# Performance work log

Hardware: AMD Instinct MI355X
Metric: run time of the kernel (lower is better)

## Reference

```python
"""Hybrid parallel-head-group block for a flow-matching / diffusion generator over latent tokens.

One trunk layer (DEPTH of them) followed by a final RMSNorm. Each layer:
  adaLN: (shift1, scale1, gate1, shift2, scale2, gate2) = SiLU(c) @ W_mod + b_mod (latents),
         and SiLU(c_ctx) @ W_mod + b_mod (context tokens, same weights).
  mixing sub-layer: h = RMSNorm(x) * (1 + scale1) + shift1; p = h @ W_in, whose columns are
    partitioned as [q | k | v | g] for the retention head group and [B | C | h] for the
    short-conv channel group. Retention: 8 heads, 2D rotary on latent q/k, per-head learned
    exponential decay, chunkwise-recurrent form, one scan per direction (own decay per
    direction), directions summed, per-head RMS norm, SiLU(g) output gate. Short conv:
    B * conv3(C * h), depthwise width-3 centred along grid rows. Both group outputs are
    concatenated and mapped by one W_out; x += gate1 * out.
  channel sub-layer: h = RMSNorm(x) * (1 + scale2) + shift2; [a | b] = h @ W_up;
    a = depthwise width-3 centred conv along grid columns (+bias); x += gate2 * (SiLU(a) * b) @ W_down.
  Context tokens (un-noised prefix) use the same weights, read only context tokens; latent
  retention scans start from the final context state of the same direction; convolutions
  treat context and latent as separate sequences.
Inputs: x (BATCH, SEQ, D_MODEL), c (BATCH, D_MODEL), ctx (BATCH, CTX_LEN, D_MODEL), c_ctx (D_MODEL,),
  per-layer weights stacked over DEPTH. Output: (BATCH, SEQ, D_MODEL) latent stream.
"""
import jax, jax.numpy as jnp
from jax import lax
import numpy as np

D_MODEL = 2048
BATCH = 2
SEQ = 8192
DEPTH = 1

GRID_W = 64
CTX_LEN = 256
MIX_WIDTH = D_MODEL
RET_WIDTH = MIX_WIDTH // 2
RET_HEADS = 8
RET_HEAD_DIM = RET_WIDTH // RET_HEADS
CONV_CH = MIX_WIDTH - RET_WIDTH
CONV_TAPS = 3
IN_WIDTH = 4 * RET_WIDTH + 3 * CONV_CH
D_FF = ((8 * D_MODEL // 3 + 255) // 256) * 256
CHUNK = 128
ROPE_THETA = 10000.0
EPS = 1e-6
N_MOD = 6


def rms_norm(x, gain):
    xf = x.astype(jnp.float32)
    y = xf * lax.rsqrt(jnp.mean(xf * xf, axis=-1, keepdims=True) + EPS)
    return (y * gain.astype(jnp.float32)).astype(x.dtype)


def modulate(h, shift, scale):
    return h * (1 + scale) + shift


def split_heads(t):
    b, n, _ = t.shape
    return t.reshape(b, n, RET_HEADS, RET_HEAD_DIM).transpose(0, 2, 1, 3)


def merge_heads(t):
    b, h, n, d = t.shape
    return t.transpose(0, 2, 1, 3).reshape(b, n, h * d)


def head_rms_norm(o):
    of = o.astype(jnp.float32)
    return (of * lax.rsqrt(jnp.mean(of * of, axis=-1, keepdims=True) + EPS)).astype(o.dtype)


def rope1d(x, pos):
    d = x.shape[-1]
    half = d // 2
    freqs = ROPE_THETA ** (-jnp.arange(0, d, 2, dtype=jnp.float32) / d)
    ang = pos[:, None] * freqs[None, :]
    cos = jnp.cos(ang).astype(x.dtype)
    sin = jnp.sin(ang).astype(x.dtype)
    x1, x2 = x[..., :half], x[..., half:]
    return jnp.concatenate([x1 * cos - x2 * sin, x1 * sin + x2 * cos], axis=-1)


def rope2d(x, row, col):
    half = x.shape[-1] // 2
    return jnp.concatenate([rope1d(x[..., :half], row), rope1d(x[..., half:], col)], axis=-1)


def conv3_along(x, w, axis):
    n = x.shape[axis]
    pad = [(0, 0)] * x.ndim
    pad[axis] = (1, 1)
    xp = jnp.pad(x, pad)
    taps = [lax.slice_in_dim(xp, i, i + n, axis=axis) for i in range(CONV_TAPS)]
    return taps[0] * w[0] + taps[1] * w[1] + taps[2] * w[2]


def dwconv3(x, w, rows, vertical):
    if rows is None:
        return conv3_along(x, w, 1)
    b, n, ch = x.shape
    xg = x.reshape(b, rows, GRID_W, ch)
    return conv3_along(xg, w, 1 if vertical else 2).reshape(b, n, ch)


def retention_dir(q, k, v, log_gamma, s0, strict):
    '''Chunkwise-recurrent retention in one scan direction.
    o_i = sum_{j<=i (j<i if strict)} gamma^(i-j) (q_i.k_j) v_j + gamma^(i+1) q_i S0.
    q, k (B,H,N,Dk); v (B,H,N,Dv); log_gamma (H,); s0 (B,H,Dk,Dv). Returns (o, final state).'''
    b, h, n, dk = q.shape
    dv = v.shape[-1]
    nc = n // CHUNK
    dt = q.dtype
    qc = q.reshape(b, h, nc, CHUNK, dk)
    kc = k.reshape(b, h, nc, CHUNK, dk)
    vc = v.reshape(b, h, nc, CHUNK, dv)
    idx = jnp.arange(CHUNK, dtype=jnp.float32)
    rel = idx[:, None] - idx[None, :]
    mask = (rel > 0) if strict else (rel >= 0)
    lg = log_gamma[:, None, None]
    dmat = jnp.where(mask[None], jnp.exp(lg * jnp.maximum(rel, 0.0)[None]), 0.0).astype(dt)
    scores = jnp.einsum('bhnid,bhnjd->bhnij', qc, kc) * dmat[None, :, None]
    inner = jnp.einsum('bhnij,bhnje->bhnie', scores, vc)
    k_decay = jnp.exp(log_gamma[:, None] * (CHUNK - 1.0 - idx)[None]).astype(dt)
    kv = jnp.einsum('bhnjd,hj,bhnje->nbhde', kc, k_decay, vc)
    chunk_decay = jnp.exp(log_gamma * CHUNK).astype(dt)[None, :, None, None]

    def step(s, kv_n):
        return chunk_decay * s + kv_n, s

    s_final, s_prev = lax.scan(step, s0, kv)
    q_decay = jnp.exp(log_gamma[:, None] * (idx + 1.0)[None]).astype(dt)
    cross = jnp.einsum('bhnid,nbhde->bhnie', qc, s_prev) * q_decay[None, :, None, :, None]
    return (inner + cross).reshape(b, h, n, dv), s_final


def context_final_state(k, v, log_gamma, reverse):
    l = k.shape[2]
    t = jnp.arange(l, dtype=jnp.float32)
    expo = t if reverse else (l - 1.0 - t)
    w = jnp.exp(log_gamma[:, None] * expo[None]).astype(k.dtype)
    return jnp.einsum('bhtd,ht,bhte->bhde', k, w, v)


def token_mixers(p, s0_f, s0_b, log_gf, log_gb, conv_w, w_out, rows, grid_pos):
    r, cc = RET_WIDTH, CONV_CH
    q = split_heads(p[..., 0:r])
    k = split_heads(p[..., r:2 * r])
    v = split_heads(p[..., 2 * r:3 * r])
    g = p[..., 3 * r:4 * r]
    bg = p[..., 4 * r:4 * r + cc]
    cg = p[..., 4 * r + cc:4 * r + 2 * cc]
    hv = p[..., 4 * r + 2 * cc:4 * r + 3 * cc]
    if grid_pos is not None:
        q = rope2d(q, grid_pos[0], grid_pos[1])
        k = rope2d(k, grid_pos[0], grid_pos[1])
    k = k * (RET_HEAD_DIM ** -0.5)
    o_f, s_f = retention_dir(q, k, v, log_gf, s0_f, False)
    o_b_rev, s_b = retention_dir(jnp.flip(q, 2), jnp.flip(k, 2), jnp.flip(v, 2), log_gb, s0_b, True)
    o = head_rms_norm(o_f + jnp.flip(o_b_rev, 2))
    ret = merge_heads(o) * jax.nn.silu(g)
    conv = bg * dwconv3(cg * hv, conv_w, rows, vertical=False)
    mix = jnp.concatenate([ret, conv], axis=-1) @ w_out
    return mix, s_f, s_b


def conv_ffn(h, w_up, conv_w, conv_b, w_down, rows):
    u = h @ w_up
    a, b = u[..., :D_FF], u[..., D_FF:]
    a = dwconv3(a, conv_w, rows, vertical=True) + conv_b
    return (jax.nn.silu(a) * b) @ w_down


def setup_inputs(seed: int = 0) -> dict:
    key = jax.random.key(seed)
    ks = jax.random.split(key, 20)
    f32 = jnp.float32

    def nrm(k, shape, scale):
        return jax.random.normal(k, shape, f32) * scale

    decay_logit = jnp.asarray(np.log(2.0 ** (5 + np.arange(RET_HEADS)) - 1.0).astype(np.float32))
    return {
        'x': nrm(ks[0], (BATCH, SEQ, D_MODEL), 1.0),
        'c': nrm(ks[1], (BATCH, D_MODEL), 1.0),
        'ctx': nrm(ks[2], (BATCH, CTX_LEN, D_MODEL), 1.0),
        'c_ctx': nrm(ks[3], (D_MODEL,), 1.0),
        'w_mod': nrm(ks[4], (DEPTH, D_MODEL, N_MOD * D_MODEL), D_MODEL ** -0.5),
        'b_mod': nrm(ks[5], (DEPTH, N_MOD * D_MODEL), 0.01),
        'norm1_g': 1.0 + nrm(ks[6], (DEPTH, D_MODEL), 0.02),
        'w_in': nrm(ks[7], (DEPTH, D_MODEL, IN_WIDTH), D_MODEL ** -0.5),
        'ret_decay_fwd': decay_logit[None] + nrm(ks[8], (DEPTH, RET_HEADS), 0.1),
        'ret_decay_bwd': decay_logit[None] + nrm(ks[9], (DEPTH, RET_HEADS), 0.1),
        'conv_w': nrm(ks[10], (DEPTH, CONV_TAPS, CONV_CH), CONV_TAPS ** -0.5),
        'w_out': nrm(ks[11], (DEPTH, MIX_WIDTH, D_MODEL), MIX_WIDTH ** -0.5),
        'norm2_g': 1.0 + nrm(ks[12], (DEPTH, D_MODEL), 0.02),
        'w_up': nrm(ks[13], (DEPTH, D_MODEL, 2 * D_FF), D_MODEL ** -0.5),
        'ffn_conv_w': nrm(ks[14], (DEPTH, CONV_TAPS, D_FF), CONV_TAPS ** -0.5),
        'ffn_conv_b': nrm(ks[15], (DEPTH, D_FF), 0.01),
        'w_down': nrm(ks[16], (DEPTH, D_FF, D_MODEL), D_FF ** -0.5),
        'final_g': 1.0 + nrm(ks[17], (D_MODEL,), 0.02),
    }


def reference(x, c, ctx, c_ctx, w_mod, b_mod, norm1_g, w_in, ret_decay_fwd, ret_decay_bwd,
              conv_w, w_out, norm2_g, w_up, ffn_conv_w, ffn_conv_b, w_down, final_g):
    b, n, _ = x.shape
    rows = n // GRID_W
    pos = jnp.arange(n, dtype=jnp.int32)
    grid_pos = ((pos // GRID_W).astype(jnp.float32), (pos % GRID_W).astype(jnp.float32))
    r = RET_WIDTH

    for layer in range(DEPTH):
        last = layer == DEPTH - 1
        mod = (jax.nn.silu(c) @ w_mod[layer] + b_mod[layer])[:, None, :]
        mod_c = jax.nn.silu(c_ctx) @ w_mod[layer] + b_mod[layer]
        sh1, sc1, g1, sh2, sc2, g2 = jnp.split(mod, N_MOD, axis=-1)
        csh1, csc1, cg1, csh2, csc2, cg2 = jnp.split(mod_c, N_MOD, axis=-1)
        log_gf = jax.nn.log_sigmoid(ret_decay_fwd[layer].astype(jnp.float32))
        log_gb = jax.nn.log_sigmoid(ret_decay_bwd[layer].astype(jnp.float32))

        hc = modulate(rms_norm(ctx, norm1_g[layer]), csh1, csc1)
        if last:
            pc = hc @ w_in[layer][:, r:3 * r]
            kc = split_heads(pc[..., :r]) * (RET_HEAD_DIM ** -0.5)
            vc = split_heads(pc[..., r:])
            s_f = context_final_state(kc, vc, log_gf, reverse=False)
            s_b = context_final_state(kc, vc, log_gb, reverse=True)
        else:
            zeros = jnp.zeros((b, RET_HEADS, RET_HEAD_DIM, RET_HEAD_DIM), hc.dtype)
            mix_c, s_f, s_b = token_mixers(hc @ w_in[layer], zeros, zeros, log_gf, log_gb,
                                           conv_w[layer], w_out[layer], None, None)
            ctx_mid = ctx + cg1 * mix_c
            hc2 = modulate(rms_norm(ctx_mid, norm2_g[layer]), csh2, csc2)
            ctx_next = ctx_mid + cg2 * conv_ffn(hc2, w_up[layer], ffn_conv_w[layer],
                                                ffn_conv_b[layer], w_down[layer], None)

        h = modulate(rms_norm(x, norm1_g[layer]), sh1, sc1)
        mix, _, _ = token_mixers(h @ w_in[layer], s_f, s_b, log_gf, log_gb,
                                 conv_w[layer], w_out[layer], rows, grid_pos)
        x = x + g1 * mix
        h2 = modulate(rms_norm(x, norm2_g[layer]), sh2, sc2)
        x = x + g2 * conv_ffn(h2, w_up[layer], ffn_conv_w[layer], ffn_conv_b[layer],
                              w_down[layer], rows)
        if not last:
            ctx = ctx_next

    return rms_norm(x, final_g)
```

## Files before the change

kernel.hip:

```cpp
#include <hip/hip_runtime.h>
#include <cstdio>
#include <cstdint>

#ifndef ONE_LAUNCH
#define ONE_LAUNCH 1
#endif

namespace pg8 {
#define PG8_LAS __attribute__((address_space(3)))
typedef unsigned short bf16_t;
typedef short bf16x8 __attribute__((ext_vector_type(8)));
typedef float f32x4 __attribute__((ext_vector_type(4)));
typedef unsigned u32x4 __attribute__((ext_vector_type(4)));
constexpr int BM = 256, BK = 64, HALF = 128, HTB = HALF * BK * 2, STAGE_BYTES = 8 * HTB, NXCD = 8, WGM = 8;

__host__ __device__ __forceinline__ int lds_byte(int r, int c) { const int st = (r >> 4) * 2 + (c >> 5), rr = r & 15, cc = c & 31, ob = rr * 64 + cc * 2; return st * 1024 + (ob ^ (((ob >> 9) & 1) << 5)); }
__host__ __device__ __forceinline__ void stage_rc(int b, int& R, int& C) { const int st = b / 1024, sb = b % 1024, swz = sb ^ (((sb >> 9) & 1) << 5); R = (st >> 1) * 16 + swz / 64; C = (st & 1) * 32 + (swz % 64) / 2; }
__host__ __device__ __forceinline__ int perm32(int rho) { const int n = rho >> 4, i = rho & 15; return 8 * (i >> 2) + 4 * n + (i & 3); }

struct Unit { int pm, pn; };
struct Gemm { const bf16_t* A; const bf16_t* Bt; int M, N, K; };

struct StaticOrder {
    int nM, nN, nwg, G, c;
// ... 53 lines not shown
        for (int bj = 0; bj < 2; ++bj)
#pragma unroll
            for (int n = 0; n < 2; ++n) gv[bj][n] = *(const f32x4*)(gp + bj * HALF + n * 16);
#pragma unroll
        for (int ai = 0; ai < 2; ++ai)
#pragma unroll
            for (int m = 0; m < 4; ++m) { const size_t off = (size_t)(row0 + ai * HALF + m * 16) * ldc + col0;
#pragma unroll
                for (int bj = 0; bj < 2; ++bj)
#pragma unroll
                    for (int n = 0; n < 2; ++n) { const f32x4 bs = *(const f32x4*)(base + off + bj * HALF + n * 16); *(f32x4*)(out + off + bj * HALF + n * 16) = bs + gv[bj][n] * acc[ai][bj][m][n]; }
                if (m & 1) asm volatile("" ::: "memory"); }
    }
};

template <class Epi, class Sched, bool ALIGN_EPI = false, bool SP2 = false>
__device__ __forceinline__ void gemm_phase(PG8_LAS unsigned char* lds, const Gemm g, const Sched& S, const Epi& E) {
    const int tid = threadIdx.x, wid = __builtin_amdgcn_readfirstlane(tid >> 6), lane = tid & 63, wr = wid >> 2, wc = wid & 3, fr = lane & 15, fq = lane >> 4;
    const int K = g.K, nt = K / BK;
    unsigned voffA[2], voffB[2];
#pragma unroll
    for (int i = 0; i < 2; ++i) { int R, C; stage_rc(tid * 16 + i * 8192, R, C); const int Rb = Epi::PERM ? ((R & ~31) + perm32(R & 31)) : R;
        voffA[i] = (unsigned)(R * K + C) * 2u; voffB[i] = (unsigned)(Rb * K + C) * 2u; }
    const size_t kstep = (size_t)(BK * 2);
    const size_t hstep = (size_t)HALF * K * 2;
    const size_t tstep = 2 * hstep;
    const unsigned ldsw = (unsigned)wid * 1024u;
    const int aoff = lds_byte(wr * 64 + fr, fq * 8), boff = lds_byte(wc * 32 + fr, fq * 8);
#define PG8_SA(b, h) (((b) * 2 + (h)) * HTB)
#define PG8_SB(b, h) ((4 + (b) * 2 + (h)) * HTB)
// ... 99 lines not shown
#undef PG8_BAR
#undef PG8_SCHED
}
}

constexpr int NWAVES = 8, NTHR = 512;
constexpr int BATCH = 2, SEQ = 8192, D = 2048, M = BATCH * SEQ, CTXL = 256, MC = BATCH * CTXL;
constexpr int RW = 1024, NH = 8, DH = 128, CCH = 1024, INW = 7168, DFF = 5632, NUP = 2 * DFF, NCHK = 64, CHK = 128;
constexpr int NMOD = 6 * D;
constexpr float EPS = 1e-6f;
constexpr float KSCALE = 0.08838834764831845f;
constexpr int NSL = 8;

constexpr size_t MiB = 1u << 20;
constexpr size_t WS_CTL = 0, CTL_ZERO_BYTES = 1 * MiB;
constexpr size_t WS_COS = 1 * MiB, WS_SIN = WS_COS + 16384, WS_PW = WS_COS + 32768, WS_MODF = WS_COS + 65536, WS_MODP = WS_COS + 262144;
constexpr int PWS = 260;
constexpr size_t WS_WOUT = 4 * MiB, WS_WUP = 12 * MiB, WS_WDN = 56 * MiB, WS_XN = 78 * MiB, WS_HC = 142 * MiB, WS_KVC = 144 * MiB, WS_BIG = 146 * MiB;
constexpr size_t WS_P = WS_BIG, WS_CAT = WS_BIG + 224 * MiB, WS_WIN = WS_CAT  , WS_UA = WS_BIG, WS_UB = WS_BIG + 176 * MiB;
constexpr size_t WS_SPV = WS_BIG + 288 * MiB;
constexpr size_t WS_CTXS = WS_BIG + 352 * MiB;
constexpr size_t WS_END = WS_CTXS + 4 * MiB;
static_assert(WS_MODP + (size_t)NSL * 3 * NMOD * 4 <= WS_WOUT, "tables");
constexpr int CW_BAR = 4096;

constexpr int LDS_BYTES = 147456;
constexpr int MISC_OFF = LDS_BYTES - 256;

#define GAS __attribute__((address_space(1)))
#define LAS __attribute__((address_space(3)))
typedef unsigned short bf16;
typedef unsigned v4u __attribute__((ext_vector_type(4)));
typedef unsigned v2u __attribute__((ext_vector_type(2)));
typedef float f32x4 __attribute__((ext_vector_type(4)));
typedef GAS unsigned gu32;
#define LDS_WAIT() asm volatile("s_waitcnt lgkmcnt(0)" ::: "memory")
#define VM_WAIT() asm volatile("s_waitcnt vmcnt(0)" ::: "memory")
__device__ __forceinline__ unsigned f2bf(float f) { unsigned u = __builtin_bit_cast(unsigned, f); return (u + 0x7fffu + ((u >> 16) & 1u)) >> 16; }
// ... 77 lines not shown
        } else {
            XB_SPIN(xb_ld(&bar[XB_XGEN(b.x)]) == gen, bar);
            __builtin_amdgcn_fence(__ATOMIC_ACQUIRE, "agent");
            asm volatile("s_waitcnt vmcnt(0)" ::: "memory");
        }
    }
    __syncthreads();
}

struct Args { const float* in[18]; float* out; unsigned char* ws; int ph_lo, ph_hi; };
enum { IN_X = 0, IN_C, IN_CTX, IN_CCTX, IN_WMOD, IN_BMOD, IN_G1, IN_WIN, IN_DECF, IN_DECB, IN_CONVW, IN_WOUT, IN_G2, IN_WUP, IN_FCW, IN_FCB, IN_WDN, IN_GF };
enum { PH_PRO = 0, PH_NORM1, PH_GEMM_IN, PH_KV, PH_SCAN, PH_RETOUT, PH_GEMM_OUT, PH_NORM2, PH_GEMM_UP, PH_GATE, PH_GEMM_DN, PH_FNORM, NPH };

template <bool PERMQK>
__device__ __forceinline__ void p0_transpose_item(const float* W, int K, int N, bf16* WT, LAS float* scr, int item, int lane) {
    const int nblk = N / 32, kb = item / nblk, nb = item % nblk, k0 = 64 * kb, n0 = 32 * nb;
#pragma unroll 8
    for (int i = 0; i < 32; ++i) { const int kk = 2 * i + (lane >> 5); scr[kk * 33 + (lane & 31)] = W[(size_t)(k0 + kk) * N + n0 + (lane & 31)]; }
    LDS_WAIT(); asm volatile("" ::: "memory");
    const int c = lane & 7;
#pragma unroll
    for (int j = 0; j < 4; ++j) { const int n = (lane >> 3) + 8 * j; const LAS float* s = scr + (8 * c) * 33 + n;
        v4u o; o.x = pk2(s[0 * 33], s[1 * 33]); o.y = pk2(s[2 * 33], s[3 * 33]); o.z = pk2(s[4 * 33], s[5 * 33]); o.w = pk2(s[6 * 33], s[7 * 33]);
        int ng = n0 + n;
        if (PERMQK) { if (ng < 2 * RW) ng = (ng & ~63) + 2 * (ng & 31) + ((ng >> 5) & 1); }
        *(GAS v4u*)(WT + (size_t)ng * K + k0 + 8 * c) = o; }
    LDS_WAIT(); asm volatile("" ::: "memory");
}

__device__ __forceinline__ void norm_row_bf16(const float* xrow, bf16* orow, const LAS float* mulT, const LAS float* addT, int lane) {
    const GAS f32x4* xr = (const GAS f32x4*)xrow + lane;
    f32x4 v[8]; float s = 0.f;
#pragma unroll
    for (int j = 0; j < 8; ++j) { v[j] = xr[64 * j]; s += (v[j].x * v[j].x + v[j].y * v[j].y) + (v[j].z * v[j].z + v[j].w * v[j].w); }
    const float rstd = rsqrtf(wave_sum(s) * (1.f / D) + EPS);
    GAS v2u* o8 = (GAS v2u*)orow + lane;
#pragma unroll
    for (int j = 0; j < 8; ++j) { const f32x4 mu = *(const LAS f32x4*)(mulT + 4 * (lane + 64 * j)), ad = *(const LAS f32x4*)(addT + 4 * (lane + 64 * j));
        const f32x4 y = v[j] * rstd * mu + ad; v2u w; w.x = pk2(y.x, y.y); w.y = pk2(y.z, y.w); o8[64 * j] = w; }
}

__global__ void __launch_bounds__(NTHR, 2) fwd_kernel(Args args) {
    extern __shared__ __attribute__((aligned(16))) unsigned char lds_raw[];
    LAS unsigned char* lds = (LAS unsigned char*)lds_raw;
    volatile LAS unsigned* MISC = (volatile LAS unsigned*)(lds + MISC_OFF);
    const int tid = threadIdx.x, lane = tid & 63, wave = __builtin_amdgcn_readfirstlane(tid >> 6);
    const int G = gridDim.x, bx = blockIdx.x;
    const int gw = bx * NWAVES + wave, NGW = G * NWAVES;
    const int gtid = bx * NTHR + tid, NGT = G * NTHR;
    unsigned char* ws = args.ws;
    const float* x = args.in[IN_X]; float* out = args.out;
    float* COS = (float*)(ws + WS_COS); float* SIN = (float*)(ws + WS_SIN); float* PW = (float*)(ws + WS_PW);
    float* MODF = (float*)(ws + WS_MODF); float* MODP = (float*)(ws + WS_MODP);
    bf16* WIN_T = (bf16*)(ws + WS_WIN); bf16* WOUT_T = (bf16*)(ws + WS_WOUT); bf16* WUP_T = (bf16*)(ws + WS_WUP); bf16* WDN_T = (bf16*)(ws + WS_WDN);
    bf16* XN = (bf16*)(ws + WS_XN); bf16* HC = (bf16*)(ws + WS_HC); bf16* KVC = (bf16*)(ws + WS_KVC);
    bf16* P = (bf16*)(ws + WS_P); bf16* CAT = (bf16*)(ws + WS_CAT); bf16* UA = (bf16*)(ws + WS_UA); bf16* UB = (bf16*)(ws + WS_UB);
    float* CTXS = (float*)(ws + WS_CTXS); bf16* SPV = (bf16*)(ws + WS_SPV);
    float* KVS = out;

    if (tid < 64) MISC[tid] = 0u;
    __syncthreads();
#if ONE_LAUNCH
    XcdBarrier bar = xcd_barrier_post((unsigned*)(ws + WS_CTL) + CW_BAR, MISC + 8);
#define GRID_BAR() xcd_barrier(bar)
#else
#define GRID_BAR() do {} while (0)
#endif
    const int lo = args.ph_lo, hi = args.ph_hi;
#ifndef PHMASK
#define PHMASK 0xFFF
#endif
#define IN(k) (((PHMASK >> (k)) & 1) && lo <= (k) && (k) < hi)
#define BOTH(k) (IN(k) && IN((k) + 1))
#ifndef REP_MASK
#define REP_MASK 0
#endif
#define REPS(k) ((((REP_MASK) >> (k)) & 1) + 1)

    if (IN(PH_PRO)) {
      for (int rep_ = 0; rep_ < REPS(PH_PRO); ++rep_) {
        LAS float* scr = (LAS float*)(lds + wave * 16384);
        constexpr int I_IN = (D / 64) * (INW / 32), I_OUT = (D / 64) * (D / 32), I_UP = (D / 64) * (NUP / 32), I_DN = (DFF / 64) * (D / 32), I_GV = NSL * (NMOD / 256);
        constexpr int NIT = I_IN + I_OUT + I_UP + I_DN + I_GV;
        for (int it = gw; it < NIT; it += NGW) {
            int r = it;
            if (r < I_IN) { p0_transpose_item<true>(args.in[IN_WIN], D, INW, WIN_T, scr, r, lane); continue; } r -= I_IN;
            if (r < I_OUT) { p0_transpose_item<false>(args.in[IN_WOUT], D, D, WOUT_T, scr, r, lane); continue; } r -= I_OUT;
            if (r < I_UP) { p0_transpose_item<false>(args.in[IN_WUP], D, NUP, WUP_T, scr, r, lane); continue; } r -= I_UP;
            if (r < I_DN) { p0_transpose_item<false>(args.in[IN_WDN], DFF, D, WDN_T, scr, r, lane); continue; } r -= I_DN;
            {
                const int s = r / (NMOD / 256), cgp = r % (NMOD / 256), col = cgp * 256 + lane * 4;
                f32x4 a0 = (f32x4){0.f, 0.f, 0.f, 0.f}, a1 = a0, a2 = a0;
                for (int kb = 0; kb < 4; ++kb) {
                    const int kbase = s * 256 + kb * 64;
                    const float c0 = silu_f(args.in[IN_C][kbase + lane]), c1 = silu_f(args.in[IN_C][D + kbase + lane]), c2 = silu_f(args.in[IN_CCTX][kbase + lane]);
                    const float* wp = args.in[IN_WMOD] + (size_t)kbase * NMOD + col;
#pragma unroll 8
// ... 17 lines not shown
    }

    if (IN(PH_NORM1)) {
      for (int rep_ = 0; rep_ < REPS(PH_NORM1); ++rep_) {
        LAS float* mulT = (LAS float*)lds;
        LAS float* addT = (LAS float*)(lds + 3 * D * 4);
        for (int i = tid; i < 3 * D; i += NTHR) { const int r = i / D, k = i % D;
            float sh = args.in[IN_BMOD][k], sc = args.in[IN_BMOD][D + k];
#pragma unroll
            for (int s = 0; s < NSL; ++s) { sh += MODP[(size_t)(s * 3 + r) * NMOD + k]; sc += MODP[(size_t)(s * 3 + r) * NMOD + D + k]; }
            mulT[i] = args.in[IN_G1][k] * (1.f + sc); addT[i] = sh; }
        for (int i = gtid; i < 3 * NMOD; i += NGT) { const int r = i / NMOD, col = i % NMOD; float a = args.in[IN_BMOD][col];
#pragma unroll
            for (int s = 0; s < NSL; ++s) a += MODP[(size_t)(s * 3 + r) * NMOD + col];
            MODF[i] = a; }
        __syncthreads();
        for (int m = gw; m < M + MC; m += NGW) {
            if (m < M) { const int b = m >> 13; norm_row_bf16(x + (size_t)m * D, XN + (size_t)m * D, mulT + b * D, addT + b * D, lane); }
            else { const int mc = m - M; norm_row_bf16(args.in[IN_CTX] + (size_t)mc * D, HC + (size_t)mc * D, mulT + 2 * D, addT + 2 * D, lane); }
        }
      }
        if (BOTH(PH_NORM1)) GRID_BAR();
    }

    if (IN(PH_GEMM_IN)) {
      for (int rep_ = 0; rep_ < REPS(PH_GEMM_IN); ++rep_) {
        __syncthreads();
        { pg8::Gemm g{XN, WIN_T, M, INW, D}; pg8::StaticOrder S; S.init(M, INW, G, bx);
          pg8::EpiBf16R E{P, INW, 0, 0, COS, SIN, 8, 4, 8, KSCALE};
          pg8::gemm_phase<pg8::EpiBf16R, pg8::StaticOrder, true, true>(lds, g, S, E); }
        { pg8::Gemm g{HC, WIN_T + (size_t)RW * D, MC, 2 * RW, D}; pg8::StaticOrder S; S.init(MC, 2 * RW, G, bx);
          pg8::EpiBf16R E{KVC, 2 * RW, 0, 0, COS, SIN, 0, 0, 4, KSCALE};
          pg8::gemm_phase<pg8::EpiBf16R, pg8::StaticOrder, true, true>(lds, g, S, E); }
      }
        if (BOTH(PH_GEMM_IN)) GRID_BAR();
    }

    if (IN(PH_KV)) {
      for (int rep_ = 0; rep_ < REPS(PH_KV); ++rep_) {
        __syncthreads();
        LAS unsigned char* Kimg = lds; LAS unsigned char* Vfimg = lds + 32768; LAS unsigned char* Vbimg = lds + 65536;
        for (int item = bx; item < BATCH * NH * NCHK + BATCH * NH * 2; item += G) {
            const bf16* kptr; const bf16* vptr; size_t stride; int wfo, wbo, h; float* outf; float* outb;
            if (item < BATCH * NH * NCHK) { const int b = item >> 9, ch = item & 63; h = (item >> 6) & 7;
                kptr = P + ((size_t)b * SEQ + (size_t)ch * CHK) * INW + RW + h * DH; vptr = kptr + RW; stride = INW; wfo = 127; wbo = 0;
                outf = KVS + ((((size_t)(0 * BATCH + b) * NH + h) * NCHK + ch) * DH) * DH; outb = KVS + ((((size_t)(1 * BATCH + b) * NH + h) * NCHK + ch) * DH) * DH; }
            else { const int r = item - BATCH * NH * NCHK, b = r >> 4, c = r & 1; h = (r >> 1) & 7;
                kptr = KVC + ((size_t)b * CTXL + (size_t)c * CHK) * (2 * RW) + h * DH; vptr = kptr + RW; stride = 2 * RW; wfo = CTXL - 1 - CHK * c; wbo = CHK * c;
                outf = CTXS + ((((size_t)(0 * BATCH + b) * NH + h) * 2 + c) * DH) * DH; outb = CTXS + ((((size_t)(1 * BATCH + b) * NH + h) * 2 + c) * DH) * DH; }
            const float* pwf = PW + (0 * NH + h) * PWS; const float* pwb = PW + (1 * NH + h) * PWS;
#pragma unroll
            for (int i = 0; i < 4; ++i) { const int p = tid + NTHR * i, row = p >> 4, c16 = p & 15;
                const v4u kq = *(const GAS v4u*)(kptr + (size_t)row * stride + c16 * 8);
                const v4u vq = *(const GAS v4u*)(vptr + (size_t)row * stride + c16 * 8);
                const float wf = pwf[wfo - row], wb = pwb[wbo + row];
                const unsigned o = off_b(row, c16);
                *(LAS v4u*)(Kimg + o) = kq; *(LAS v4u*)(Vfimg + o) = scale_pk8(vq, wf); *(LAS v4u*)(Vbimg + o) = scale_pk8(vq, wb); }
            __syncthreads();
            {
                const unsigned g4 = lane >> 4, fr = lane & 15; const int dkg = wave >> 1, dvh = wave & 1;
                f32x4 accf[4][2], accb[4][2];
#pragma unroll
                for (int mt = 0; mt < 4; ++mt)
#pragma unroll
// ... 2 lines not shown
                for (int ks = 0; ks < 4; ++ks) {
                    bf16x8 kf[2];
#pragma unroll
                    for (int nt = 0; nt < 2; ++nt) kf[nt] = tr_frag(Kimg, lane, 32 * ks + 8 * g4, 32 * ks + 8 * g4 + 4, 2 * dkg + nt);
#pragma unroll
                    for (int mt = 0; mt < 4; ++mt) {
                        const bf16x8 vf = tr_frag(Vfimg, lane, 32 * ks + 8 * g4, 32 * ks + 8 * g4 + 4, 4 * dvh + mt);
                        const bf16x8 vb = tr_frag(Vbimg, lane, 32 * ks + 8 * g4, 32 * ks + 8 * g4 + 4, 4 * dvh + mt);
#pragma unroll
                        for (int nt = 0; nt < 2; ++nt) { accf[mt][nt] = __builtin_amdgcn_mfma_f32_16x16x32_bf16(vf, kf[nt], accf[mt][nt], 0, 0, 0); accb[mt][nt] = __builtin_amdgcn_mfma_f32_16x16x32_bf16(vb, kf[nt], accb[mt][nt], 0, 0, 0); }
                    }
                }
#pragma unroll
                for (int mt = 0; mt < 4; ++mt)
#pragma unroll
                    for (int nt = 0; nt < 2; ++nt) { const size_t o = (size_t)(16 * (2 * dkg + nt) + fr) * DH + 16 * (4 * dvh + mt) + 4 * g4;
                        *(f32x4*)(outf + o) = accf[mt][nt]; *(f32x4*)(outb + o) = accb[mt][nt]; }
            }
            __syncthreads();
        }
        for (int item = bx; item < M / 64; item += G) {
            const int c8 = tid & 127, tg = tid >> 7;
            const size_t n0 = (size_t)item * 64 + tg * 16;
            const float* cw = args.in[IN_CONVW];
            float w0[8], w1[8], w2[8];
#pragma unroll
            for (int e = 0; e < 8; ++e) { w0[e] = cw[c8 * 8 + e]; w1[e] = cw[CCH + c8 * 8 + e]; w2[e] = cw[2 * CCH + c8 * 8 + e]; }
            float pv[8], cv[8], nv[8];
            auto ldch = [&](size_t n, float* o) { const v4u cq = *(const GAS v4u*)(P + n * INW + 5 * RW + c8 * 8), hq = *(const GAS v4u*)(P + n * INW + 6 * RW + c8 * 8);
                o[0] = bflo(cq.x) * bflo(hq.x); o[1] = bfhi(cq.x) * bfhi(hq.x); o[2] = bflo(cq.y) * bflo(hq.y); o[3] = bfhi(cq.y) * bfhi(hq.y);
                o[4] = bflo(cq.z) * bflo(hq.z); o[5] = bfhi(cq.z) * bfhi(hq.z); o[6] = bflo(cq.w) * bflo(hq.w); o[7] = bfhi(cq.w) * bfhi(hq.w); };
            if (tg > 0) ldch(n0 - 1, pv); else {
// ... 18 lines not shown
        if (BOTH(PH_KV)) GRID_BAR();
    }

    if (IN(PH_SCAN)) {
      for (int rep_ = 0; rep_ < REPS(PH_SCAN); ++rep_) {
        for (int e4 = gtid; e4 < 2 * BATCH * NH * DH * DH / 4; e4 += NGT) {
            const int dv4 = e4 & 31, dk = (e4 >> 5) & 127, h = (e4 >> 12) & 7, b = (e4 >> 15) & 1, dir = e4 >> 16;
            const float* pw = PW + (dir * NH + h) * PWS;
            const float* c0 = CTXS + ((((size_t)(dir * BATCH + b) * NH + h) * 2 + 0) * DH) * DH + (size_t)dk * DH + dv4 * 4;
            f32x4 s = *(const f32x4*)c0 + *(const f32x4*)(c0 + (size_t)DH * DH);
            const float cd = pw[CHK];
            const size_t boff = (((size_t)(dir * BATCH + b) * NH + h) * NCHK) * DH * DH + (size_t)dk * DH + dv4 * 4;
#pragma unroll 8
            for (int i = 0; i < NCHK; ++i) {
                const int n = dir ? (NCHK - 1 - i) : i;
                const f32x4 t = *(const f32x4*)(KVS + boff + (size_t)n * DH * DH);
                v2u w; w.x = pk2(s.x, s.y); w.y = pk2(s.z, s.w);
                *(GAS v2u*)(SPV + boff + (size_t)n * DH * DH) = w;
                s = s * cd + t;
            }
        }
      }
        if (BOTH(PH_SCAN)) GRID_BAR();
    }

    if (IN(PH_RETOUT)) {
      for (int rep_ = 0; rep_ < REPS(PH_RETOUT); ++rep_) {
        __syncthreads();
        LAS unsigned char* Qi = lds; LAS unsigned char* Ki = lds + 32768; LAS unsigned char* Vi = lds + 65536; LAS unsigned char* Si = lds + 98304;
        LAS float* pwl = (LAS float*)(lds + 131072);
        for (int item = bx; item < BATCH * NH * NCHK; item += G) {
// ... 69 lines not shown
                const float rstd = rsqrtf(ss * (1.f / DH) + EPS);
                const bf16* gp = P + (tok0 + i_in) * INW + 3 * RW + h * DH + 4 * g4;
                bf16* op = CAT + (tok0 + i_in) * D + h * DH + 4 * g4;
#pragma unroll
                for (int nt = 0; nt < 8; ++nt) { const v2u gq = *(const GAS v2u*)(gp + 16 * nt);
                    v2u w; w.x = pk2(o[nt].x * rstd * silu_f(bflo(gq.x)), o[nt].y * rstd * silu_f(bfhi(gq.x))); w.y = pk2(o[nt].z * rstd * silu_f(bflo(gq.y)), o[nt].w * rstd * silu_f(bfhi(gq.y)));
                    *(GAS v2u*)(op + 16 * nt) = w; }
            }
            __syncthreads();
        }
      }
        if (BOTH(PH_RETOUT)) GRID_BAR();
    }

    if (IN(PH_GEMM_OUT)) {
      for (int rep_ = 0; rep_ < REPS(PH_GEMM_OUT); ++rep_) {
        __syncthreads();
        pg8::Gemm g{CAT, WOUT_T, M, D, D}; pg8::StaticOrder S; S.init(M, D, G, bx);
        pg8::EpiRes E{x, out, D, MODF + 2 * D, NMOD};
        pg8::gemm_phase<pg8::EpiRes, pg8::StaticOrder, true, true>(lds, g, S, E);
      }
        if (BOTH(PH_GEMM_OUT)) GRID_BAR();
    }

    if (IN(PH_NORM2)) {
      for (int rep_ = 0; rep_ < REPS(PH_NORM2); ++rep_) {
        __syncthreads();
        LAS float* mulT = (LAS float*)lds; LAS float* addT = (LAS float*)(lds + 2 * D * 4);
        for (int i = tid; i < 2 * D; i += NTHR) { const int r = i / D, k = i % D;
            mulT[i] = args.in[IN_G2][k] * (1.f + MODF[(size_t)r * NMOD + 4 * D + k]); addT[i] = MODF[(size_t)r * NMOD + 3 * D + k]; }
        __syncthreads();
        for (int m = gw; m < M; m += NGW) { const int b = m >> 13; norm_row_bf16(out + (size_t)m * D, XN + (size_t)m * D, mulT + b * D, addT + b * D, lane); }
      }
        if (BOTH(PH_NORM2)) GRID_BAR();
    }

    if (IN(PH_GEMM_UP)) {
      for (int rep_ = 0; rep_ < REPS(PH_GEMM_UP); ++rep_) {
        __syncthreads();
        pg8::Gemm g{XN, WUP_T, M, NUP, D}; pg8::StaticOrder S; S.init(M, NUP, G, bx);
        pg8::EpiBf16R E{UA, DFF, DFF, (size_t)(WS_UB - WS_UA) / 2, COS, SIN, 0, 0, 0, 1.f};
        pg8::gemm_phase<pg8::EpiBf16R, pg8::StaticOrder, true, true>(lds, g, S, E);
      }
        if (BOTH(PH_GEMM_UP)) GRID_BAR();
    }

    if (IN(PH_GATE)) {
      for (int rep_ = 0; rep_ < REPS(PH_GATE); ++rep_) {
        const float* fw = args.in[IN_FCW]; const float* fb = args.in[IN_FCB];
        for (int idx = gtid; idx < M * (DFF / 8); idx += NGT) {
            const int n = idx / (DFF / 8), c8 = idx % (DFF / 8), grow = (n & (SEQ - 1)) >> 6;
            const size_t off = (size_t)n * DFF + c8 * 8;
            const v4u z = (v4u){0u, 0u, 0u, 0u};
            const v4u a0 = grow > 0 ? *(const GAS v4u*)(UA + off - (size_t)64 * DFF) : z;
            const v4u a1 = *(const GAS v4u*)(UA + off);
            const v4u a2 = grow < 127 ? *(const GAS v4u*)(UA + off + (size_t)64 * DFF) : z;
            const v4u bq = *(const GAS v4u*)(UB + off);
            const float A0[8] = {bflo(a0.x), bfhi(a0.x), bflo(a0.y), bfhi(a0.y), bflo(a0.z), bfhi(a0.z), bflo(a0.w), bfhi(a0.w)};
            const float A1[8] = {bflo(a1.x), bfhi(a1.x), bflo(a1.y), bfhi(a1.y), bflo(a1.z), bfhi(a1.z), bflo(a1.w), bfhi(a1.w)};
            const float A2[8] = {bflo(a2.x), bfhi(a2.x), bflo(a2.y), bfhi(a2.y), bflo(a2.z), bfhi(a2.z), bflo(a2.w), bfhi(a2.w)};
            const float BB[8] = {bflo(bq.x), bfhi(bq.x), bflo(bq.y), bfhi(bq.y), bflo(bq.z), bfhi(bq.z), bflo(bq.w), bfhi(bq.w)};
            float o[8];
#pragma unroll
            for (int e = 0; e < 8; ++e) { const int c = c8 * 8 + e; const float av = fw[c] * A0[e] + fw[DFF + c] * A1[e] + fw[2 * DFF + c] * A2[e] + fb[c]; o[e] = silu_f(av) * BB[e]; }
            v4u w; w.x = pk2(o[0], o[1]); w.y = pk2(o[2], o[3]); w.z = pk2(o[4], o[5]); w.w = pk2(o[6], o[7]);
            *(GAS v4u*)(UB + off) = w;
        }
      }
        if (BOTH(PH_GATE)) GRID_BAR();
    }

    if (IN(PH_GEMM_DN)) {
      for (int rep_ = 0; rep_ < REPS(PH_GEMM_DN); ++rep_) {
        __syncthreads();
        pg8::Gemm g{UB, WDN_T, M, D, DFF}; pg8::StaticOrder S; S.init(M, D, G, bx);
        pg8::EpiRes E{out, out, D, MODF + 5 * D, NMOD};
        pg8::gemm_phase<pg8::EpiRes, pg8::StaticOrder, true, true>(lds, g, S, E);
      }
        if (BOTH(PH_GEMM_DN)) GRID_BAR();
    }

    if (IN(PH_FNORM)) {
        const float* gfin = args.in[IN_GF];
        for (int m = gw; m < M; m += NGW) {
            GAS f32x4* xr = (GAS f32x4*)(out + (size_t)m * D) + lane;
            f32x4 v[8]; float s = 0.f;
#pragma unroll
            for (int j = 0; j < 8; ++j) { v[j] = xr[64 * j]; s += (v[j].x * v[j].x + v[j].y * v[j].y) + (v[j].z * v[j].z + v[j].w * v[j].w); }
            const float rstd = rsqrtf(wave_sum(s) * (1.f / D) + EPS);
#pragma unroll
            for (int j = 0; j < 8; ++j) { const f32x4 gg = *(const f32x4*)(gfin + 4 * (lane + 64 * j)); xr[64 * j] = v[j] * rstd * gg; }
        }
// ... 31 lines not shown
```

Baseline: 2.144 ms.

## Fuse second RMSNorm into out-projection epilogue and fold shift into up-proj bias

Drops the separate NORM2 pass and its grid barrier. The W_out GEMM epilogue now writes the residual, a gain*(1+scale2)-scaled bf16 copy, and per-tile partial sums of squares. The W_up epilogue rescales rows by rsqrt of the summed partials and adds a precomputed bias, shift2 @ W_up. The change also stores per-chunk KV states in bf16 instead of fp32, widens the weight-transpose tiles to 64x64, and adds debug macros for repeated or null-epilogue GEMM timing. In exchange the scale is applied before the bf16 cast, the shift is added through the folded bias, and the KV states lose precision.

```diff
diff --git a/kernel.hip b/kernel.hip
--- a/kernel.hip
+++ b/kernel.hip
@@ -2,6 +2,12 @@
 #include <cstdio>
 #include <cstdint>
 
+#ifndef GP_ALIGN
+#define GP_ALIGN true
+#endif
+#ifndef GP_SP2
+#define GP_SP2 true
+#endif
 #ifndef ONE_LAUNCH
 #define ONE_LAUNCH 1
 #endif
@@ -91,6 +97,75 @@
     }
 };
 
+struct EpiResNorm {
+    static constexpr bool PERM = false, AFTER_DRAIN = false;
+    const float* base; float* out; int ldc; const float* gate; int gate_bstride; const float* mul; bf16_t* xn; float* rowss;
+    __device__ __forceinline__ void operator()(const f32x4 (&acc)[2][2][4][2], const Unit& u, int wr, int wc, int fr, int fq) const {
+        const int row0 = u.pm * BM + wr * 64 + fr, col0 = u.pn * BM + wc * 32 + 4 * fq, b = (u.pm * BM) >> 13;
+        const float* gp = gate + (size_t)b * gate_bstride + col0; const float* mp = mul + (size_t)b * ldc + col0;
+        f32x4 gv[2][2];
+#pragma unroll
+        for (int bj = 0; bj < 2; ++bj)
+#pragma unroll
+            for (int n = 0; n < 2; ++n) gv[bj][n] = *(const f32x4*)(gp + bj * HALF + n * 16);
+#pragma unroll
+        for (int ai = 0; ai < 2; ++ai)
+#pragma unroll
+            for (int m = 0; m < 4; ++m) { const int r = row0 + ai * HALF + m * 16; const size_t off = (size_t)r * ldc + col0; float ss = 0.f;
+#pragma unroll
+                for (int bj = 0; bj < 2; ++bj)
+#pragma unroll
+                    for (int n = 0; n < 2; ++n) { const f32x4 bs = *(const f32x4*)(base + off + bj * HALF + n * 16); const f32x4 mv = *(const f32x4*)(mp + bj * HALF + n * 16);
+                        const f32x4 v = bs + gv[bj][n] * acc[ai][bj][m][n]; *(f32x4*)(out + off + bj * HALF + n * 16) = v;
+                        ss += (v[0] * v[0] + v[1] * v[1]) + (v[2] * v[2] + v[3] * v[3]);
+                        const f32x4 y = v * mv; unsigned w0 = cvt_pk_bf16(y[0], y[1]), w1 = cvt_pk_bf16(y[2], y[3]);
+                        typedef unsigned u32x2 __attribute__((ext_vector_type(2))); *(u32x2*)(xn + off + bj * HALF + n * 16) = (u32x2){w0, w1}; }
+                ss += __shfl_xor(ss, 16); ss += __shfl_xor(ss, 32);
+                if (fq == 0) rowss[(size_t)r * 32 + 4 * u.pn + wc] = ss;
+                if (m & 1) asm volatile("" ::: "memory"); }
+    }
+};
+struct EpiUp {
+    static constexpr bool PERM = true, AFTER_DRAIN = false;
+    bf16_t* O; int ldc; int split_cols; size_t split_stride; const float* bias; int bias_bstride; const PG8_LAS float* rs; int pm_cached; const float* rowss; float inv_d, eps;
+    __device__ __forceinline__ void operator()(const f32x4 (&acc)[2][2][4][2], const Unit& u, int wr, int wc, int fr, int fq) const {
+        const int row0 = u.pm * BM + wr * 64 + fr; int colt = u.pn * BM; bf16_t* base = O;
+        { const int t = colt / split_cols; base += (size_t)t * split_stride; colt -= t * split_cols; }
+        const int col0 = colt + wc * 32 + 8 * fq; const float* bp = bias + (size_t)((u.pm * BM) >> 13) * bias_bstride + u.pn * BM + wc * 32 + 8 * fq;
+        f32x4 bv[2][2];
+#pragma unroll
+        for (int bj = 0; bj < 2; ++bj)
+#pragma unroll
+            for (int n = 0; n < 2; ++n) bv[bj][n] = *(const f32x4*)(bp + bj * HALF + 4 * n);
+#pragma unroll
+        for (int ai = 0; ai < 2; ++ai)
+#pragma unroll
+            for (int m = 0; m < 4; ++m) { const int rl = ai * HALF + wr * 64 + m * 16 + fr; const int r = u.pm * BM + rl; float rsv;
+                if (u.pm == pm_cached) rsv = rs[rl];
+                else { float t = 0.f; for (int i = 0; i < 32; ++i) t += rowss[(size_t)r * 32 + i]; rsv = rsqrtf(t * inv_d + eps); }
+                bf16_t* rowp = base + (size_t)r * ldc + col0;
+#pragma unroll
+                for (int bj = 0; bj < 2; ++bj) { const f32x4 v0 = acc[ai][bj][m][0] * rsv + bv[bj][0], v1 = acc[ai][bj][m][1] * rsv + bv[bj][1];
+                    u32x4 w; w.x = cvt_pk_bf16(v0[0], v0[1]); w.y = cvt_pk_bf16(v0[2], v0[3]); w.z = cvt_pk_bf16(v1[0], v1[1]); w.w = cvt_pk_bf16(v1[2], v1[3]);
+                    *(u32x4*)(rowp + bj * HALF) = w; } }
+    }
+};
+struct EpiNull {
+    static constexpr bool PERM = true, AFTER_DRAIN = false;
+    __device__ __forceinline__ void operator()(const f32x4 (&acc)[2][2][4][2], const Unit&, int, int, int, int) const {
+#pragma unroll
+        for (int ai = 0; ai < 2; ++ai)
+#pragma unroll
+            for (int bj = 0; bj < 2; ++bj)
+#pragma unroll
+                for (int m = 0; m < 4; ++m)
+#pragma unroll
+                    for (int n = 0; n < 2; ++n) asm volatile("" :: "v"(acc[ai][bj][m][n]));
+    }
+};
+struct SameTileOrder : StaticOrder {
+    __host__ __device__ bool next(int i, Unit& u) const { const long L = (long)i * G + c; if (L >= nwg) return false; u.pm = 0; u.pn = c % nN; return true; }
+};
 template <class Epi, class Sched, bool ALIGN_EPI = false, bool SP2 = false>
 __device__ __forceinline__ void gemm_phase(PG8_LAS unsigned char* lds, const Gemm g, const Sched& S, const Epi& E) {
     const int tid = threadIdx.x, wid = __builtin_amdgcn_readfirstlane(tid >> 6), lane = tid & 63, wr = wid >> 2, wc = wid & 3, fr = lane & 15, fq = lane >> 4;
@@ -220,14 +295,15 @@
 
 constexpr size_t MiB = 1u << 20;
 constexpr size_t WS_CTL = 0, CTL_ZERO_BYTES = 1 * MiB;
-constexpr size_t WS_COS = 1 * MiB, WS_SIN = WS_COS + 16384, WS_PW = WS_COS + 32768, WS_MODF = WS_COS + 65536, WS_MODP = WS_COS + 262144;
+constexpr size_t WS_COS = 1 * MiB, WS_SIN = WS_COS + 16384, WS_PW = WS_COS + 32768, WS_MODF = WS_COS + 65536, WS_MUL2 = WS_COS + 212992, WS_BIAS2 = WS_COS + 229376, WS_MODP = WS_COS + 524288;
 constexpr int PWS = 260;
 constexpr size_t WS_WOUT = 4 * MiB, WS_WUP = 12 * MiB, WS_WDN = 56 * MiB, WS_XN = 78 * MiB, WS_HC = 142 * MiB, WS_KVC = 144 * MiB, WS_BIG = 146 * MiB;
 constexpr size_t WS_P = WS_BIG, WS_CAT = WS_BIG + 224 * MiB, WS_WIN = WS_CAT  , WS_UA = WS_BIG, WS_UB = WS_BIG + 176 * MiB;
 constexpr size_t WS_SPV = WS_BIG + 288 * MiB;
 constexpr size_t WS_CTXS = WS_BIG + 352 * MiB;
-constexpr size_t WS_END = WS_CTXS + 4 * MiB;
-static_assert(WS_MODP + (size_t)NSL * 3 * NMOD * 4 <= WS_WOUT, "tables");
+constexpr size_t WS_ROWSS = WS_CTXS + 4 * MiB;
+constexpr size_t WS_END = WS_ROWSS + 2 * MiB;
+static_assert(WS_MODP + (size_t)NSL * 3 * NMOD * 4 <= WS_WOUT && WS_BIAS2 + 2 * (size_t)NUP * 4 <= WS_MODP && WS_MUL2 + 2 * D * 4 <= WS_BIAS2 && WS_MODF + 3 * (size_t)NMOD * 4 <= WS_MUL2, "tables");
 constexpr int CW_BAR = 4096;
 
 constexpr int LDS_BYTES = 147456;
@@ -335,14 +411,17 @@
 
 template <bool PERMQK>
 __device__ __forceinline__ void p0_transpose_item(const float* W, int K, int N, bf16* WT, LAS float* scr, int item, int lane) {
-    const int nblk = N / 32, kb = item / nblk, nb = item % nblk, k0 = 64 * kb, n0 = 32 * nb;
-#pragma unroll 8
-    for (int i = 0; i < 32; ++i) { const int kk = 2 * i + (lane >> 5); scr[kk * 33 + (lane & 31)] = W[(size_t)(k0 + kk) * N + n0 + (lane & 31)]; }
+    const int nblk = N / 64, kb = item / nblk, nb = item % nblk, k0 = 64 * kb, n0 = 64 * nb;
+    f32x4 v[16];
+#pragma unroll
+    for (int i = 0; i < 16; ++i) v[i] = *(const f32x4*)(W + (size_t)(k0 + 4 * i + (lane >> 4)) * N + n0 + 4 * (lane & 15));
+#pragma unroll
+    for (int i = 0; i < 16; ++i) { LAS float* d = scr + (4 * i + (lane >> 4)) * 65 + 4 * (lane & 15); d[0] = v[i].x; d[1] = v[i].y; d[2] = v[i].z; d[3] = v[i].w; }
     LDS_WAIT(); asm volatile("" ::: "memory");
     const int c = lane & 7;
 #pragma unroll
-    for (int j = 0; j < 4; ++j) { const int n = (lane >> 3) + 8 * j; const LAS float* s = scr + (8 * c) * 33 + n;
-        v4u o; o.x = pk2(s[0 * 33], s[1 * 33]); o.y = pk2(s[2 * 33], s[3 * 33]); o.z = pk2(s[4 * 33], s[5 * 33]); o.w = pk2(s[6 * 33], s[7 * 33]);
+    for (int j = 0; j < 8; ++j) { const int n = (lane >> 3) + 8 * j; const LAS float* s = scr + (8 * c) * 65 + n;
+        v4u o; o.x = pk2(s[0 * 65], s[1 * 65]); o.y = pk2(s[2 * 65], s[3 * 65]); o.z = pk2(s[4 * 65], s[5 * 65]); o.w = pk2(s[6 * 65], s[7 * 65]);
         int ng = n0 + n;
         if (PERMQK) { if (ng < 2 * RW) ng = (ng & ~63) + 2 * (ng & 31) + ((ng >> 5) & 1); }
         *(GAS v4u*)(WT + (size_t)ng * K + k0 + 8 * c) = o; }
@@ -372,12 +451,12 @@
     unsigned char* ws = args.ws;
     const float* x = args.in[IN_X]; float* out = args.out;
     float* COS = (float*)(ws + WS_COS); float* SIN = (float*)(ws + WS_SIN); float* PW = (float*)(ws + WS_PW);
-    float* MODF = (float*)(ws + WS_MODF); float* MODP = (float*)(ws + WS_MODP);
+    float* MODF = (float*)(ws + WS_MODF); float* MODP = (float*)(ws + WS_MODP); float* MUL2 = (float*)(ws + WS_MUL2); float* BIAS2 = (float*)(ws + WS_BIAS2); float* ROWSS = (float*)(ws + WS_ROWSS);
     bf16* WIN_T = (bf16*)(ws + WS_WIN); bf16* WOUT_T = (bf16*)(ws + WS_WOUT); bf16* WUP_T = (bf16*)(ws + WS_WUP); bf16* WDN_T = (bf16*)(ws + WS_WDN);
     bf16* XN = (bf16*)(ws + WS_XN); bf16* HC = (bf16*)(ws + WS_HC); bf16* KVC = (bf16*)(ws + WS_KVC);
     bf16* P = (bf16*)(ws + WS_P); bf16* CAT = (bf16*)(ws + WS_CAT); bf16* UA = (bf16*)(ws + WS_UA); bf16* UB = (bf16*)(ws + WS_UB);
     float* CTXS = (float*)(ws + WS_CTXS); bf16* SPV = (bf16*)(ws + WS_SPV);
-    float* KVS = out;
+    bf16* KVS = (bf16*)out;
 
     if (tid < 64) MISC[tid] = 0u;
     __syncthreads();
@@ -397,11 +476,15 @@
 #define REP_MASK 0
 #endif
 #define REPS(k) ((((REP_MASK) >> (k)) & 1) + 1)
+#ifndef GEMM_REP_SEL
+#define GEMM_REP_SEL 0
+#endif
+#define GEMM_REP_ID 15
 
     if (IN(PH_PRO)) {
       for (int rep_ = 0; rep_ < REPS(PH_PRO); ++rep_) {
-        LAS float* scr = (LAS float*)(lds + wave * 16384);
-        constexpr int I_IN = (D / 64) * (INW / 32), I_OUT = (D / 64) * (D / 32), I_UP = (D / 64) * (NUP / 32), I_DN = (DFF / 64) * (D / 32), I_GV = NSL * (NMOD / 256);
+        LAS float* scr = (LAS float*)(lds + wave * 16640);
+        constexpr int I_IN = (D / 64) * (INW / 64), I_OUT = (D / 64) * (D / 64), I_UP = (D / 64) * (NUP / 64), I_DN = (DFF / 64) * (D / 64), I_GV = NSL * (NMOD / 256);
         constexpr int NIT = I_IN + I_OUT + I_UP + I_DN + I_GV;
         for (int it = gw; it < NIT; it += NGW) {
             int r = it;
@@ -449,7 +532,27 @@
 #pragma unroll
             for (int s = 0; s < NSL; ++s) a += MODP[(size_t)(s * 3 + r) * NMOD + col];
             MODF[i] = a; }
+        LAS float* sh2T = (LAS float*)(lds + 6 * D * 4);
+        for (int i = tid; i < 2 * D; i += NTHR) { const int r = i / D, k = i % D; float sh = args.in[IN_BMOD][3 * D + k];
+#pragma unroll
+            for (int s = 0; s < NSL; ++s) sh += MODP[(size_t)(s * 3 + r) * NMOD + 3 * D + k];
+            sh2T[i] = sh; }
+        if (gtid < 2 * D) { const int r = gtid / D, k = gtid % D; float sc = args.in[IN_BMOD][4 * D + k];
+#pragma unroll
+            for (int s = 0; s < NSL; ++s) sc += MODP[(size_t)(s * 3 + r) * NMOD + 4 * D + k];
+            MUL2[gtid] = args.in[IN_G2][k] * (1.f + sc); }
         __syncthreads();
+        for (int col = gw; col < NUP; col += NGW) {
+            const bf16* wrow = WUP_T + (size_t)col * D; float s0 = 0.f, s1 = 0.f;
+#pragma unroll
+            for (int j = 0; j < 4; ++j) { const int k0 = 8 * (lane + 64 * j); const v4u wq = *(const GAS v4u*)(wrow + k0);
+                const float wv[8] = {bflo(wq.x), bfhi(wq.x), bflo(wq.y), bfhi(wq.y), bflo(wq.z), bfhi(wq.z), bflo(wq.w), bfhi(wq.w)};
+                const f32x4 a0 = *(const LAS f32x4*)(sh2T + k0), a1 = *(const LAS f32x4*)(sh2T + k0 + 4), c0 = *(const LAS f32x4*)(sh2T + D + k0), c1 = *(const LAS f32x4*)(sh2T + D + k0 + 4);
+                s0 += (wv[0] * a0.x + wv[1] * a0.y) + (wv[2] * a0.z + wv[3] * a0.w) + (wv[4] * a1.x + wv[5] * a1.y) + (wv[6] * a1.z + wv[7] * a1.w);
+                s1 += (wv[0] * c0.x + wv[1] * c0.y) + (wv[2] * c0.z + wv[3] * c0.w) + (wv[4] * c1.x + wv[5] * c1.y) + (wv[6] * c1.z + wv[7] * c1.w); }
+            s0 = wave_sum(s0); s1 = wave_sum(s1);
+            if (lane == 0) { BIAS2[col] = s0; BIAS2[NUP + col] = s1; }
+        }
         for (int m = gw; m < M + MC; m += NGW) {
             if (m < M) { const int b = m >> 13; norm_row_bf16(x + (size_t)m * D, XN + (size_t)m * D, mulT + b * D, addT + b * D, lane); }
             else { const int mc = m - M; norm_row_bf16(args.in[IN_CTX] + (size_t)mc * D, HC + (size_t)mc * D, mulT + 2 * D, addT + 2 * D, lane); }
@@ -459,14 +562,18 @@
     }
 
     if (IN(PH_GEMM_IN)) {
-      for (int rep_ = 0; rep_ < REPS(PH_GEMM_IN); ++rep_) {
+      {
         __syncthreads();
         { pg8::Gemm g{XN, WIN_T, M, INW, D}; pg8::StaticOrder S; S.init(M, INW, G, bx);
           pg8::EpiBf16R E{P, INW, 0, 0, COS, SIN, 8, 4, 8, KSCALE};
-          pg8::gemm_phase<pg8::EpiBf16R, pg8::StaticOrder, true, true>(lds, g, S, E); }
+          pg8::gemm_phase<pg8::EpiBf16R, pg8::StaticOrder, GP_ALIGN, GP_SP2>(lds, g, S, E);
+          if (REPS(GEMM_REP_ID) == 2 && GEMM_REP_SEL == __LINE__) pg8::gemm_phase<pg8::EpiBf16R, pg8::StaticOrder, GP_ALIGN, GP_SP2>(lds, g, S, E);
+          if (GEMM_REP_SEL == 9001) { pg8::EpiNull EN; pg8::gemm_phase<pg8::EpiNull, pg8::StaticOrder, GP_ALIGN, GP_SP2>(lds, g, S, EN); }
+          if (GEMM_REP_SEL == 9002) { pg8::EpiNull EN; pg8::SameTileOrder S2; S2.init(M, INW, G, bx); pg8::gemm_phase<pg8::EpiNull, pg8::SameTileOrder, GP_ALIGN, GP_SP2>(lds, g, S2, EN); } }
         { pg8::Gemm g{HC, WIN_T + (size_t)RW * D, MC, 2 * RW, D}; pg8::StaticOrder S; S.init(MC, 2 * RW, G, bx);
           pg8::EpiBf16R E{KVC, 2 * RW, 0, 0, COS, SIN, 0, 0, 4, KSCALE};
-          pg8::gemm_phase<pg8::EpiBf16R, pg8::StaticOrder, true, true>(lds, g, S, E); }
+          pg8::gemm_phase<pg8::EpiBf16R, pg8::StaticOrder, GP_ALIGN, GP_SP2>(lds, g, S, E);
+          if (REPS(GEMM_REP_ID) == 2 && GEMM_REP_SEL == __LINE__) pg8::gemm_phase<pg8::EpiBf16R, pg8::StaticOrder, GP_ALIGN, GP_SP2>(lds, g, S, E); }
       }
         if (BOTH(PH_GEMM_IN)) GRID_BAR();
     }
@@ -476,13 +583,13 @@
         __syncthreads();
         LAS unsigned char* Kimg = lds; LAS unsigned char* Vfimg = lds + 32768; LAS unsigned char* Vbimg = lds + 65536;
         for (int item = bx; item < BATCH * NH * NCHK + BATCH * NH * 2; item += G) {
-            const bf16* kptr; const bf16* vptr; size_t stride; int wfo, wbo, h; float* outf; float* outb;
+            const bf16* kptr; const bf16* vptr; size_t stride; int wfo, wbo, h; size_t ooff; bool ctxi;
             if (item < BATCH * NH * NCHK) { const int b = item >> 9, ch = item & 63; h = (item >> 6) & 7;
                 kptr = P + ((size_t)b * SEQ + (size_t)ch * CHK) * INW + RW + h * DH; vptr = kptr + RW; stride = INW; wfo = 127; wbo = 0;
-                outf = KVS + ((((size_t)(0 * BATCH + b) * NH + h) * NCHK + ch) * DH) * DH; outb = KVS + ((((size_t)(1 * BATCH + b) * NH + h) * NCHK + ch) * DH) * DH; }
+                ooff = ((((size_t)b * NH + h) * NCHK + ch) * DH) * DH; ctxi = false; }
             else { const int r = item - BATCH * NH * NCHK, b = r >> 4, c = r & 1; h = (r >> 1) & 7;
                 kptr = KVC + ((size_t)b * CTXL + (size_t)c * CHK) * (2 * RW) + h * DH; vptr = kptr + RW; stride = 2 * RW; wfo = CTXL - 1 - CHK * c; wbo = CHK * c;
-                outf = CTXS + ((((size_t)(0 * BATCH + b) * NH + h) * 2 + c) * DH) * DH; outb = CTXS + ((((size_t)(1 * BATCH + b) * NH + h) * 2 + c) * DH) * DH; }
+                ooff = ((((size_t)b * NH + h) * 2 + c) * DH) * DH; ctxi = true; }
             const float* pwf = PW + (0 * NH + h) * PWS; const float* pwb = PW + (1 * NH + h) * PWS;
 #pragma unroll
             for (int i = 0; i < 4; ++i) { const int p = tid + NTHR * i, row = p >> 4, c16 = p & 15;
@@ -515,8 +622,10 @@
 #pragma unroll
                 for (int mt = 0; mt < 4; ++mt)
 #pragma unroll
-                    for (int nt = 0; nt < 2; ++nt) { const size_t o = (size_t)(16 * (2 * dkg + nt) + fr) * DH + 16 * (4 * dvh + mt) + 4 * g4;
-                        *(f32x4*)(outf + o) = accf[mt][nt]; *(f32x4*)(outb + o) = accb[mt][nt]; }
+                    for (int nt = 0; nt < 2; ++nt) { const size_t o = ooff + (size_t)(16 * (2 * dkg + nt) + fr) * DH + 16 * (4 * dvh + mt) + 4 * g4;
+                        if (ctxi) { *(f32x4*)(CTXS + o) = accf[mt][nt]; *(f32x4*)(CTXS + (size_t)BATCH * NH * 2 * DH * DH + o) = accb[mt][nt]; }
+                        else { v2u wf_, wb_; wf_.x = pk2(accf[mt][nt].x, accf[mt][nt].y); wf_.y = pk2(accf[mt][nt].z, accf[mt][nt].w); wb_.x = pk2(accb[mt][nt].x, accb[mt][nt].y); wb_.y = pk2(accb[mt][nt].z, accb[mt][nt].w);
+                            *(GAS v2u*)(KVS + o) = wf_; *(GAS v2u*)(KVS + (size_t)BATCH * NH * NCHK * DH * DH + o) = wb_; } }
             }
             __syncthreads();
         }
@@ -565,7 +674,7 @@
 #pragma unroll 8
             for (int i = 0; i < NCHK; ++i) {
                 const int n = dir ? (NCHK - 1 - i) : i;
-                const f32x4 t = *(const f32x4*)(KVS + boff + (size_t)n * DH * DH);
+                const v2u tq = *(const GAS v2u*)(KVS + boff + (size_t)n * DH * DH); const f32x4 t = (f32x4){bflo(tq.x), bfhi(tq.x), bflo(tq.y), bfhi(tq.y)};
                 v2u w; w.x = pk2(s.x, s.y); w.y = pk2(s.z, s.w);
                 *(GAS v2u*)(SPV + boff + (size_t)n * DH * DH) = w;
                 s = s * cd + t;
@@ -665,33 +774,30 @@
     }
 
     if (IN(PH_GEMM_OUT)) {
-      for (int rep_ = 0; rep_ < REPS(PH_GEMM_OUT); ++rep_) {
+      {
         __syncthreads();
         pg8::Gemm g{CAT, WOUT_T, M, D, D}; pg8::StaticOrder S; S.init(M, D, G, bx);
-        pg8::EpiRes E{x, out, D, MODF + 2 * D, NMOD};
-        pg8::gemm_phase<pg8::EpiRes, pg8::StaticOrder, true, true>(lds, g, S, E);
+        pg8::EpiResNorm E{x, out, D, MODF + 2 * D, NMOD, MUL2, XN, ROWSS};
+        pg8::gemm_phase<pg8::EpiResNorm, pg8::StaticOrder, GP_ALIGN, GP_SP2>(lds, g, S, E);
+        if (REPS(GEMM_REP_ID) == 2 && GEMM_REP_SEL == __LINE__) pg8::gemm_phase<pg8::EpiResNorm, pg8::StaticOrder, GP_ALIGN, GP_SP2>(lds, g, S, E);
       }
         if (BOTH(PH_GEMM_OUT)) GRID_BAR();
     }
 
-    if (IN(PH_NORM2)) {
-      for (int rep_ = 0; rep_ < REPS(PH_NORM2); ++rep_) {
-        __syncthreads();
-        LAS float* mulT = (LAS float*)lds; LAS float* addT = (LAS float*)(lds + 2 * D * 4);
-        for (int i = tid; i < 2 * D; i += NTHR) { const int r = i / D, k = i % D;
-            mulT[i] = args.in[IN_G2][k] * (1.f + MODF[(size_t)r * NMOD + 4 * D + k]); addT[i] = MODF[(size_t)r * NMOD + 3 * D + k]; }
-        __syncthreads();
-        for (int m = gw; m < M; m += NGW) { const int b = m >> 13; norm_row_bf16(out + (size_t)m * D, XN + (size_t)m * D, mulT + b * D, addT + b * D, lane); }
-      }
-        if (BOTH(PH_NORM2)) GRID_BAR();
-    }
-
     if (IN(PH_GEMM_UP)) {
-      for (int rep_ = 0; rep_ < REPS(PH_GEMM_UP); ++rep_) {
+      {
         __syncthreads();
         pg8::Gemm g{XN, WUP_T, M, NUP, D}; pg8::StaticOrder S; S.init(M, NUP, G, bx);
-        pg8::EpiBf16R E{UA, DFF, DFF, (size_t)(WS_UB - WS_UA) / 2, COS, SIN, 0, 0, 0, 1.f};
-        pg8::gemm_phase<pg8::EpiBf16R, pg8::StaticOrder, true, true>(lds, g, S, E);
+        LAS float* rsl = (LAS float*)(lds + 131072);
+        pg8::Unit u0; int pm0 = -1; if (S.next(0, u0)) pm0 = u0.pm;
+        if (pm0 >= 0 && tid < 256) { const float* rp = ROWSS + ((size_t)pm0 * 256 + tid) * 32; float t = 0.f;
+#pragma unroll
+            for (int i = 0; i < 8; ++i) { const f32x4 q = *(const f32x4*)(rp + 4 * i); t += (q.x + q.y) + (q.z + q.w); }
+            rsl[tid] = rsqrtf(t * (1.f / D) + EPS); }
+        __syncthreads();
+        pg8::EpiUp E{UA, DFF, DFF, (size_t)(WS_UB - WS_UA) / 2, BIAS2, NUP, rsl, pm0, ROWSS, 1.f / D, EPS};
+        pg8::gemm_phase<pg8::EpiUp, pg8::StaticOrder, GP_ALIGN, GP_SP2>(lds, g, S, E);
+        if (REPS(GEMM_REP_ID) == 2 && GEMM_REP_SEL == __LINE__) pg8::gemm_phase<pg8::EpiUp, pg8::StaticOrder, GP_ALIGN, GP_SP2>(lds, g, S, E);
       }
         if (BOTH(PH_GEMM_UP)) GRID_BAR();
     }
@@ -722,11 +828,12 @@
     }
 
     if (IN(PH_GEMM_DN)) {
-      for (int rep_ = 0; rep_ < REPS(PH_GEMM_DN); ++rep_) {
+      {
         __syncthreads();
         pg8::Gemm g{UB, WDN_T, M, D, DFF}; pg8::StaticOrder S; S.init(M, D, G, bx);
         pg8::EpiRes E{out, out, D, MODF + 5 * D, NMOD};
-        pg8::gemm_phase<pg8::EpiRes, pg8::StaticOrder, true, true>(lds, g, S, E);
+        pg8::gemm_phase<pg8::EpiRes, pg8::StaticOrder, GP_ALIGN, GP_SP2>(lds, g, S, E);
+        if (REPS(GEMM_REP_ID) == 2 && GEMM_REP_SEL == __LINE__) pg8::gemm_phase<pg8::EpiRes, pg8::StaticOrder, GP_ALIGN, GP_SP2>(lds, g, S, E);
       }
         if (BOTH(PH_GEMM_DN)) GRID_BAR();
     }
```

Result: no change. 2.114 ms (-1.4%).
